# Kernel optimization log

Measured on AMD Instinct MI355X. Metric: run time of the kernel, lower is better.

The kernel has to match this reference:

```python
import math
import jax, jax.numpy as jnp
from jax import lax
import numpy as np

D_MODEL = 1024
BATCH = 16
SEQ = 256
DEPTH = 4
DEC_BATCH = 4
DEC_SEQ = 2048
PAST_LEN = 512

GRID_W = 64
HEAD_DIM = 64
GROUP_W = D_MODEL // 4
N_HEADS_GRP = GROUP_W // HEAD_DIM
DA_SUB = HEAD_DIM // 2
CONV_K = 3
MLA_Q_RANK = 256
MLA_KV_RANK = 128
MLA_NOPE = 64
MLA_ROPE = 32
MLA_V = 64
MLA_SCALE = (MLA_NOPE + MLA_ROPE) ** -0.5
NA_WIN_H = 8
NA_WIN_W = 16
NA_COL_BLOCK = 16
NA_BAND_W = 2 * NA_WIN_W
ROPE_BASE = 10000.0
Q_BLOCK = 128
EPS = 1e-6
NEG_INF = -1e30
IN_SIZES = (GROUP_W,) * 8 + (MLA_Q_RANK, MLA_KV_RANK, MLA_ROPE, GROUP_W) + (GROUP_W,) * 4
D_IN = sum(IN_SIZES)


def rms_norm(x, g):
    xf = x.astype(jnp.float32)
    y = xf * lax.rsqrt(jnp.mean(xf * xf, axis=-1, keepdims=True) + EPS)
    return (y * g.astype(jnp.float32)).astype(x.dtype)


def adaln(cvec, w, b):
    m = jax.nn.silu(cvec) @ w + b
    return jnp.split(m, 3, axis=-1)


def in_projection(x, shift, scale, norm_g, w_in):
    h = rms_norm(x, norm_g) * (1.0 + scale) + shift
    u = h @ w_in
    parts, off = [], 0
    for n in IN_SIZES:
        parts.append(u[..., off:off + n])
        off += n
    return parts


def out_projection(ys, zs, w_out):
    y = jnp.concatenate([yb * jax.nn.silu(z) for yb, z in zip(ys, zs)], axis=-1)
    return y @ w_out


def axial_rope_tables(T, rot_dim):
    t = jnp.arange(T)
    rows = (t // GRID_W).astype(jnp.float32)
    cols = (t % GRID_W).astype(jnp.float32)
    half = rot_dim // 2
    inv = 1.0 / (ROPE_BASE ** (jnp.arange(0, half, 2, dtype=jnp.float32) / half))
    ar = rows[:, None] * inv
    ac = cols[:, None] * inv
    ang = jnp.concatenate([ar, ar, ac, ac], axis=-1)
    return jnp.cos(ang), jnp.sin(ang)


def apply_axial_rope(x, cos, sin):
    T, R = cos.shape
    q4 = R // 4
    xs = x.reshape(*x.shape[:-1], 2, 2, q4)
    rot = jnp.stack([-xs[..., 1, :], xs[..., 0, :]], axis=-2).reshape(x.shape)
    bshape = (1, T) + (1,) * (x.ndim - 3) + (R,)
    out = x.astype(jnp.float32) * cos.reshape(bshape) + rot.astype(jnp.float32) * sin.reshape(bshape)
    return out.astype(x.dtype)


def map_query_blocks(fn, *qs):
    bsz, S = qs[0].shape[:2]
    nb = S // Q_BLOCK
    blocks = tuple(jnp.swapaxes(q.reshape(bsz, nb, Q_BLOCK, *q.shape[2:]), 0, 1) for q in qs)
    out = lax.map(lambda blk: fn(*blk), blocks)
    out = jnp.swapaxes(out, 0, 1)
    return out.reshape(bsz, S, *out.shape[3:])


def dense_attend(q, k, v, scale):
    s = jnp.einsum('bqhd,bkhd->bhqk', q, k).astype(jnp.float32) * scale
    p = jax.nn.softmax(s, axis=-1)
    return jnp.einsum('bhqk,bkhe->bqhe', p.astype(v.dtype), v)


def diff_lambda(lam_vecs, lam_init):
    lv = lam_vecs.astype(jnp.float32)
    return jnp.exp(jnp.sum(lv[0] * lv[1])) - jnp.exp(jnp.sum(lv[2] * lv[3])) + lam_init


def diff_attend(q, k, v, lam, lam_init, subln_g):
    s = jnp.einsum('bqhcd,bkhcd->bchqk', q, k).astype(jnp.float32) * (DA_SUB ** -0.5)
    p = jax.nn.softmax(s, axis=-1)
    attn = p[:, 0] - lam * p[:, 1]
    o = jnp.einsum('bhqk,bkhe->bqhe', attn.astype(v.dtype), v)
    return rms_norm(o, subln_g) * (1.0 - lam_init)


def short_conv(u, w):
    return lax.conv_general_dilated(
        u, w[:, None, :], window_strides=(1,), padding=[(CONV_K // 2, CONV_K // 2)],
        dimension_numbers=('NWC', 'WIO', 'NWC'), feature_group_count=u.shape[-1])


def mla_compress(cq, ckv, p):
    bsz, T = cq.shape[:2]
    q = (rms_norm(cq, p['mla_q_norm_g']) @ p['mla_w_uq']).reshape(bsz, T, N_HEADS_GRP, MLA_NOPE + MLA_ROPE)
    return q[..., :MLA_NOPE], q[..., MLA_NOPE:], rms_norm(ckv, p['mla_kv_norm_g'])


def mla_expand(ckv_n, w_ukv):
    bsz, K = ckv_n.shape[:2]
    kv = (ckv_n @ w_ukv).reshape(bsz, K, N_HEADS_GRP, MLA_NOPE + MLA_V)
    return kv[..., :MLA_NOPE], kv[..., MLA_NOPE:]


def mla_attend(qn, qp, kn, kp, v):
    s = (jnp.einsum('bqhd,bkhd->bhqk', qn, kn)
         + jnp.einsum('bqhr,bkr->bhqk', qp, kp)).astype(jnp.float32) * MLA_SCALE
    p = jax.nn.softmax(s, axis=-1)
    return jnp.einsum('bhqk,bkhe->bqhe', p.astype(v.dtype), v)


def neighbourhood_attend(q, k, v, ctx_k, ctx_v, rpb):
    bsz, T, H, d = q.shape
    rows = T // GRID_W
    wr = min(NA_WIN_H, rows)
    ncb = GRID_W // NA_COL_BLOCK
    r = np.arange(rows)
    row_idx = np.clip(r - wr // 2, 0, rows - wr)[:, None] + np.arange(wr)
    j = np.arange(ncb)
    band_start = np.clip(j * NA_COL_BLOCK - NA_WIN_W // 2, 0, GRID_W - NA_BAND_W)
    col_idx = band_start[:, None] + np.arange(NA_BAND_W)
    qcol = j[:, None] * NA_COL_BLOCK + np.arange(NA_COL_BLOCK)
    win_start = np.clip(qcol - NA_WIN_W // 2, 0, GRID_W - NA_WIN_W)
    col_mask = ((col_idx[:, None, :] >= win_start[:, :, None])
                & (col_idx[:, None, :] < win_start[:, :, None] + NA_WIN_W))
    dy = row_idx - r[:, None] + NA_WIN_H - 1
    dx = np.clip(col_idx[:, None, :] - qcol[:, :, None] + NA_WIN_W - 1, 0, 2 * NA_WIN_W - 2)
    bias = rpb[:, dy[:, None, None, :, None], dx[None, :, :, None, :]].astype(jnp.float32)
    bias = jnp.where(col_mask[None, None, :, :, None, :], bias, NEG_INF)
    bias = bias.transpose(1, 2, 0, 3, 4, 5).reshape(rows, ncb, H, NA_COL_BLOCK, wr * NA_BAND_W)

    qg = q.reshape(bsz, rows, ncb, NA_COL_BLOCK, H, d)
    ri = row_idx[:, None, :, None]
    ci = col_idx[None, :, None, :]

    def gather_band(a):
        g = a.reshape(bsz, rows, GRID_W, H, d)[:, ri, ci]
        return g.transpose(0, 1, 2, 5, 3, 4, 6).reshape(bsz, rows, ncb, H, wr * NA_BAND_W, d)

    kb = gather_band(k)
    vb = gather_band(v)
    scale = d ** -0.5
    s_loc = jnp.einsum('brjqhd,brjhkd->brjhqk', qg, kb).astype(jnp.float32) * scale + bias[None]
    s_ctx = jnp.einsum('brjqhd,blhd->brjhql', qg, ctx_k).astype(jnp.float32) * scale
    p = jax.nn.softmax(jnp.concatenate([s_loc, s_ctx], axis=-1), axis=-1)
    k_loc = wr * NA_BAND_W
    o = (jnp.einsum('brjhqk,brjhkd->brjqhd', p[..., :k_loc].astype(v.dtype), vb)
         + jnp.einsum('brjhql,blhd->brjqhd', p[..., k_loc:].astype(v.dtype), ctx_v))
    return o.reshape(bsz, T, H, d)


def context_layer(x, mod, p, lam_init):
    bsz, L, _ = x.shape
    H = N_HEADS_GRP
    shift, scale, gate = mod
    (aq, ak, av, az, bb, bc, bh, bz, cq, ckv, ckpe, cz, dq, dk, dv, dz) = in_projection(
        x, shift, scale, p['norm_g'], p['w_in'])
    aq = aq.reshape(bsz, L, H, 2, DA_SUB)
    ak = ak.reshape(bsz, L, H, 2, DA_SUB)
    av = av.reshape(bsz, L, H, HEAD_DIM)
    lam = diff_lambda(p['da_lambda'], lam_init)
    ya = map_query_blocks(lambda qb: diff_attend(qb, ak, av, lam, lam_init, p['da_subln_g']), aq)
    yb = bb * short_conv(bc * bh, p['conv_w'])
    qn, qp, ckv_n = mla_compress(cq, ckv, p)
    kn, vc = mla_expand(ckv_n, p['mla_w_ukv'])
    yc = map_query_blocks(lambda a, b: mla_attend(a, b, kn, ckpe, vc), qn, qp)
    dq = dq.reshape(bsz, L, H, HEAD_DIM)
    dk = dk.reshape(bsz, L, H, HEAD_DIM)
    dv = dv.reshape(bsz, L, H, HEAD_DIM)
    yd = map_query_blocks(lambda qb: dense_attend(qb, dk, dv, HEAD_DIM ** -0.5), dq)
    y = out_projection([ya.reshape(bsz, L, GROUP_W), yb, yc.reshape(bsz, L, GROUP_W), yd.reshape(bsz, L, GROUP_W)],
                       [az, bz, cz, dz], p['w_out'])
    x = x + gate * y
    return x, (ak.reshape(bsz, L, H, HEAD_DIM), av, ckv_n, ckpe, dk, dv)


def latent_layer(x, mod, p, lam_init, ctx):
    bsz, T, _ = x.shape
    H = N_HEADS_GRP
    ctx_ak, ctx_av, ctx_ckv, ctx_kpe, ctx_dk, ctx_dv = ctx
    L = ctx_ak.shape[1]
    shift, scale, gate = mod
    (aq, ak, av, az, bb, bc, bh, bz, cq, ckv, ckpe, cz, dq, dk, dv, dz) = in_projection(
        x, shift, scale, p['norm_g'], p['w_in'])
    cos_a, sin_a = axial_rope_tables(T, DA_SUB)
    aq = apply_axial_rope(aq.reshape(bsz, T, H, 2, DA_SUB), cos_a, sin_a)
    ak = apply_axial_rope(ak.reshape(bsz, T, H, 2, DA_SUB), cos_a, sin_a)
    k_all = jnp.concatenate([ctx_ak.reshape(bsz, L, H, 2, DA_SUB), ak], axis=1)
    v_all = jnp.concatenate([ctx_av, av.reshape(bsz, T, H, HEAD_DIM)], axis=1)
    lam = diff_lambda(p['da_lambda'], lam_init)
    ya = map_query_blocks(lambda qb: diff_attend(qb, k_all, v_all, lam, lam_init, p['da_subln_g']), aq)
    yb = bb * short_conv(bc * bh, p['conv_w'])
    cos_c, sin_c = axial_rope_tables(T, MLA_ROPE)
    qn, qp, ckv_n = mla_compress(cq, ckv, p)
    qp = apply_axial_rope(qp, cos_c, sin_c)
    kp_all = jnp.concatenate([ctx_kpe, apply_axial_rope(ckpe, cos_c, sin_c)], axis=1)
    kn, vc = mla_expand(jnp.concatenate([ctx_ckv, ckv_n], axis=1), p['mla_w_ukv'])
    yc = map_query_blocks(lambda a, b: mla_attend(a, b, kn, kp_all, vc), qn, qp)
    yd = neighbourhood_attend(dq.reshape(bsz, T, H, HEAD_DIM), dk.reshape(bsz, T, H, HEAD_DIM),
                              dv.reshape(bsz, T, H, HEAD_DIM), ctx_dk, ctx_dv, p['na_rpb'])
    y = out_projection([ya.reshape(bsz, T, GROUP_W), yb, yc.reshape(bsz, T, GROUP_W), yd.reshape(bsz, T, GROUP_W)],
                       [az, bz, cz, dz], p['w_out'])
    return x + gate * y


def setup_inputs(seed: int = 0) -> dict:
    key = jax.random.key(seed)
    ks = jax.random.split(key, 24)
    H = N_HEADS_GRP

    def nrm(k, shape, s):
        return jax.random.normal(k, shape, jnp.float32) * s

    return {
        'x_prompt': nrm(ks[0], (BATCH, SEQ, D_MODEL), 1.0),
        'x_sample': nrm(ks[1], (DEC_BATCH, DEC_SEQ, D_MODEL), 1.0),
        'cache_a_k': nrm(ks[2], (DEC_BATCH, DEPTH, PAST_LEN, H, HEAD_DIM), 1.0),
        'cache_a_v': nrm(ks[3], (DEC_BATCH, DEPTH, PAST_LEN, H, HEAD_DIM), 1.0),
        'cache_c_kv': nrm(ks[4], (DEC_BATCH, DEPTH, PAST_LEN, MLA_KV_RANK), 1.0),
# ... rest of the reference not shown
```

## Files before the change

kernel.hip:

```cpp
#include <hip/hip_runtime.h>
#include <hip/hip_cooperative_groups.h>
#include <stdint.h>
#include <stdio.h>
namespace cg = cooperative_groups;

#ifndef MEGA
#define MEGA 1
#endif
#ifndef FUSE_N
#define FUSE_N 0
#endif
#ifndef REPEAT_MASK
#define REPEAT_MASK 0
#endif

#define DI __device__ __forceinline__
#define LAS __attribute__((address_space(3)))
#define GAS __attribute__((address_space(1)))
typedef unsigned short bf16_t;
typedef short bf16x8 __attribute__((ext_vector_type(8)));
typedef short s16x4 __attribute__((ext_vector_type(4)));
typedef float f32x16 __attribute__((ext_vector_type(16)));
typedef float f32x4 __attribute__((ext_vector_type(4)));
typedef float f32x2 __attribute__((ext_vector_type(2)));
// ... 454 lines not shown
#pragma unroll
            for (int i = 0; i < 4; ++i) a += v[q][i][0] * v[q][i][0] + v[q][i][1] * v[q][i][1] + v[q][i][2] * v[q][i][2] + v[q][i][3] * v[q][i][3];
            ss[q] = a;
        }
#pragma unroll
        for (int o = 32; o >= 1; o >>= 1) {
#pragma unroll
            for (int q = 0; q < 4; ++q) ss[q] += shx(ss[q], o);
        }
#pragma unroll
        for (int q = 0; q < 4; ++q) {
            const float r = rsqrtf(ss[q] * (1.f / 1024.f) + eps_());
#pragma unroll
            for (int i = 0; i < 4; ++i) {
                const f32x4 o = v[q][i] * r * ca[i] + cb[i];
                u32x2 wv = {pk2(o[0], o[1]), pk2(o[2], o[3])};
                *(u32x2*)(H + (size_t)(r4 + q) * DM + lane * 4 + 256 * i) = wv;
            }
        }
    }
}
DI void phaseN(const Params& P, int layer) { phaseN_rows(P, layer, bidx() * 32, NTOK, gridDim.x * 32); }
DI void phaseFinal_rows(const Params& P, int row0, int rend, int rstep) {
    const int lane = tidx() & 63, w = tidx() >> 6;
    const float* g = P.in[23];
    f32x4 cg[4];
#pragma unroll
    for (int i = 0; i < 4; ++i) cg[i] = *(const f32x4*)(g + lane * 4 + 256 * i);
    for (int rb = row0; rb < rend; rb += rstep) {
        const int r4 = rb + 4 * w;
        f32x4 v[4][4];
#pragma unroll
        for (int q = 0; q < 4; ++q) {
            const float* x = P.out + (size_t)(r4 + q) * DM;
#pragma unroll
            for (int i = 0; i < 4; ++i) v[q][i] = *(const f32x4*)(x + lane * 4 + 256 * i);
        }
        float ss[4];
#pragma unroll
        for (int q = 0; q < 4; ++q) {
            float a = 0.f;
#pragma unroll
            for (int i = 0; i < 4; ++i) a += v[q][i][0] * v[q][i][0] + v[q][i][1] * v[q][i][1] + v[q][i][2] * v[q][i][2] + v[q][i][3] * v[q][i][3];
            ss[q] = a;
        }
#pragma unroll
        for (int o = 32; o >= 1; o >>= 1) {
#pragma unroll
            for (int q = 0; q < 4; ++q) ss[q] += shx(ss[q], o);
        }
#pragma unroll
        for (int q = 0; q < 4; ++q) {
            const float r = rsqrtf(ss[q] * (1.f / 1024.f) + eps_());
#pragma unroll
            for (int i = 0; i < 4; ++i) *(f32x4*)(P.out + (size_t)(r4 + q) * DM + lane * 4 + 256 * i) = v[q][i] * r * cg[i];
        }
    }
}

namespace pg8 {
#define PG8_LAS __attribute__((address_space(3)))
typedef unsigned short bf16_t;
typedef short bf16x8 __attribute__((ext_vector_type(8)));
typedef float f32x4 __attribute__((ext_vector_type(4)));
typedef unsigned u32x4 __attribute__((ext_vector_type(4)));
constexpr int BM = 256, BK = 64, HALF = 128, HTB = HALF * BK * 2  , STAGE_BYTES = 8 * HTB, NXCD = 8, WGM = 8;

__host__ __device__ __forceinline__ int lds_byte(int r, int c) { const int st = (r >> 4) * 2 + (c >> 5), rr = r & 15, cc = c & 31, ob = rr * 64 + cc * 2; return st * 1024 + (ob ^ (((ob >> 9) & 1) << 5)); }
__host__ __device__ __forceinline__ void stage_rc(int b, int& R, int& C) { const int st = b / 1024, sb = b % 1024, swz = sb ^ (((sb >> 9) & 1) << 5); R = (st >> 1) * 16 + swz / 64; C = (st & 1) * 32 + (swz % 64) / 2; }
// ... 256 lines not shown
                        if (lat) rope8(v, t, fq); else sf8t(out + O_SKPE + srow * 32 + fq2 * 8, v, bsrc);
                        bf16_t* kr = KC + (size_t)r2 * KCS + 64 + fq2 * 8;
                        const u32x4 w = pack8t(v, bsrc);
#pragma unroll
                        for (int h = 0; h < 4; ++h) *(u32x4*)(kr + h * 160) = w;
                    }
                    asm volatile("" ::: "memory");
                }
        }
    }
    template <int BJ>
    DI void half(const pg8::f32x4 (&acc)[2][2][4][2], const pg8::Unit& u, int wr, int wc, int fr, int fq) const {
        const int c32 = u.pn * 8 + BJ * 4 + wc;
        if (c32 < 8) rows<0, BJ>(acc, u, wr, wc, fr, fq, c32);
        else if (c32 < 16) rows<1, BJ>(acc, u, wr, wc, fr, fq, c32);
        else if (c32 < 24) rows<2, BJ>(acc, u, wr, wc, fr, fq, c32);
        else if (c32 < 32 || (c32 >= 56 && c32 < 64) || (c32 >= 76 && c32 < 84) || (c32 >= 108 && c32 < 116)) rows<3, BJ>(acc, u, wr, wc, fr, fq, c32);
        else if (c32 < 56) rows<4, BJ>(acc, u, wr, wc, fr, fq, c32);
        else if (c32 < 72) rows<5, BJ>(acc, u, wr, wc, fr, fq, c32);
        else if (c32 < 76) rows<6, BJ>(acc, u, wr, wc, fr, fq, c32);
        else if (c32 < 92) rows<7, BJ>(acc, u, wr, wc, fr, fq, c32);
        else if (c32 < 100) rows<8, BJ>(acc, u, wr, wc, fr, fq, c32);
        else if (c32 < 108) rows<9, BJ>(acc, u, wr, wc, fr, fq, c32);
        else if (c32 == 116) rows<10, BJ>(acc, u, wr, wc, fr, fq, c32);
    }
    DI void operator()(const pg8::f32x4 (&acc)[2][2][4][2], const pg8::Unit& u, int wr, int wc, int fr, int fq) const {
        asm volatile("" : "+v"(fr), "+v"(fq));
        half<0>(acc, u, wr, wc, fr, fq);
        half<1>(acc, u, wr, wc, fr, fq);
    }
};


DI void store16_wt(void* p, f32x4 v) { asm volatile("global_store_dwordx4 %0, %1, off sc1\n\ts_nop 1" :: "v"(p), "v"(v)); }
DI void dep_signal(unsigned* ctr) {
    asm volatile("s_waitcnt vmcnt(0)" ::: "memory");
    __syncthreads();
    if (tidx() == 0) (void)__hip_atomic_fetch_add(ctr, 1u, __ATOMIC_RELAXED, __HIP_MEMORY_SCOPE_AGENT);
}
DI void dep_wait(unsigned* ctr, unsigned target) {
    if (tidx() == 0) {
        unsigned sp = 0;
        while (__hip_atomic_load(ctr, __ATOMIC_RELAXED, __HIP_MEMORY_SCOPE_AGENT) < target) {
            __builtin_amdgcn_s_sleep(2);
            if (++sp > (1u << 22)) break;
        }
        __builtin_amdgcn_fence(__ATOMIC_ACQUIRE, "agent");
        asm volatile("s_waitcnt vmcnt(0)" ::: "memory");
    }
    __syncthreads();
}

struct EpiP3G {
    static constexpr bool PERM = true, AFTER_DRAIN = false;
    const Params* pp; int layer;
    DI void operator()(const pg8::f32x4 (&acc)[2][2][4][2], const pg8::Unit& u, int wr, int wc, int fr, int fq) const {
        asm volatile("" : "+v"(fr), "+v"(fq));
        const float* const x0c = pp->in[0]; const float* const x0l = pp->in[1]; float* const out = pp->out; const float* const mod = (const float*)(pp->ws + WS_MOD);
        const int mi = (u.pm < 16) ? 0 : 1 + ((u.pm - 16) >> 3);
        const float* gate = mod + (size_t)(layer * 5 + mi) * 3072 + 2048;
#pragma unroll
        for (int bj = 0; bj < 2; ++bj) {
            const int c8 = u.pn * 256 + bj * 128 + wc * 32 + fq * 8;
            const f32x4 g0 = *(const f32x4*)(gate + c8), g1 = *(const f32x4*)(gate + c8 + 4);
#pragma unroll
            for (int ai = 0; ai < 2; ++ai)
#pragma unroll
                for (int m = 0; m < 4; ++m) {
                    const int r = u.pm * 256 + ai * 128 + wr * 64 + m * 16 + fr;
                    bf16_t* const xb = (bf16_t*)(pp->ws + WS_XB) + (size_t)r * DM + c8;
                    f32x4 a, b;
                    if (layer == 0) {
                        const float* xin = (r < NCTX) ? x0c + (size_t)r * DM : x0l + (size_t)(r - NCTX) * DM;
                        a = *(const f32x4*)(xin + c8); b = *(const f32x4*)(xin + c8 + 4);
                    } else {
                        const u32x4 xv = *(const u32x4*)xb;
                        a = (f32x4){bf2f(xv[0] & 0xffffu), bf2f(xv[0] >> 16), bf2f(xv[1] & 0xffffu), bf2f(xv[1] >> 16)};
                        b = (f32x4){bf2f(xv[2] & 0xffffu), bf2f(xv[2] >> 16), bf2f(xv[3] & 0xffffu), bf2f(xv[3] >> 16)};
                    }
                    a = a + g0 * acc[ai][bj][m][0]; b = b + g1 * acc[ai][bj][m][1];
                    if (layer + 1 < DEPTH) {
                        u32x4 wv = {pk2(a[0], a[1]), pk2(a[2], a[3]), pk2(b[0], b[1]), pk2(b[2], b[3])};
                        *(u32x4*)xb = wv;
                    } else {
                        *(f32x4*)(out + (size_t)r * DM + c8) = a;
                        *(f32x4*)(out + (size_t)r * DM + c8 + 4) = b;
                    }
                }
        }
    }
};

struct ARowPlain { const bf16_t* base; int ld; DI const bf16_t* row(int m) const { return base + (size_t)m * ld; } };

struct EpiP1 {
    bf16_t* U; bf16_t* KC; float* SSQ; const float* rope; float* out; const float* gkv; int l;
    DI void operator()(int m, int c32, float* v) const {
        const bool lat = (m >= NCTX);
        const int t = (m - NCTX) & 2047;
        const size_t srow = lat ? 0 : ((size_t)((m >> 8) * 4 + l) * 256 + (m & 255));
        bf16_t* urow = U + (size_t)m * USTR + c32 * 32;
        if (c32 < 8) {
            if (lat) rope32(v, rope, t);
#pragma unroll
            for (int j = 0; j < 32; ++j) v[j] *= SC_A;
            store_bf16x32(urow, v);
        } else if (c32 < 16) {
            if (lat) rope32(v, rope, t); else store_f32x32(out + O_SAK + srow * 256 + (c32 - 8) * 32, v);
            store_bf16x32(urow, v);
        } else if (c32 < 24) {
            if (!lat) store_f32x32(out + O_SAV + srow * 256 + (c32 - 16) * 32, v);
            store_bf16x32(urow, v);
        } else if (c32 < 32 || (c32 >= 56 && c32 < 64) || (c32 >= 76 && c32 < 84) || (c32 >= 108 && c32 < 116)) {
#pragma unroll
            for (int j = 0; j < 32; ++j) v[j] = siluf(v[j]);
            store_bf16x32(urow, v);
        } else if (c32 < 56) {
            store_bf16x32(urow, v);
        } else if (c32 < 72) {
            float ss = 0.f;
#pragma unroll
// ... 95 lines not shown
                        }
#pragma unroll
                        for (int j = 0; j < 8; ++j) v[j] *= SC_C;
                        EpiP1G::st8(QC + (size_t)r * 384 + c32 * 32 + fq * 8, v);
                        asm volatile("" ::: "memory");
                    }
            }
        }
    }
};
struct EpiKVG {
    static constexpr bool PERM = true, AFTER_DRAIN = false;
    bf16_t* dst0;
    DI void operator()(const pg8::f32x4 (&acc)[2][2][4][2], const pg8::Unit& u, int wr, int wc, int fr, int fq) const {
        asm volatile("" : "+v"(fr), "+v"(fq));
#pragma unroll
        for (int bj = 0; bj < 2; ++bj) {
            const int c32 = u.pn * 8 + bj * 4 + wc, head = c32 >> 2, part = c32 & 3;
            const int coff = head * 160 + (part < 2 ? part * 32 : 96 + (part - 2) * 32) + fq * 8;
#pragma unroll
            for (int ai = 0; ai < 2; ++ai)
#pragma unroll
                for (int m = 0; m < 4; ++m) {
                    const int rl = ai * 128 + wr * 64 + m * 16 + fr;
                    float v[8];
#pragma unroll
                    for (int j = 0; j < 4; ++j) { v[j] = acc[ai][bj][m][0][j]; v[4 + j] = acc[ai][bj][m][1][j]; }
                    EpiP1G::st8(dst0 + (size_t)rl * KCS + coff, v);
                }
        }
    }
};
struct PQUnit {
    int pm, pn;
    DI bool next(int i, pg8::Unit& u) const { if (i) return false; u.pm = pm; u.pn = pn; return true; }
    DI void a_ready(const pg8::Unit&) const {}
    DI void done(const pg8::Unit&) const {}
};
constexpr int NP1B_UNITS = 208;
DI void phaseP1(const Params& P, LAS unsigned char* lds, int layer, int phase_id) {
    unsigned* dep = (unsigned*)(P.ws + WS_CTL) + CW_DEP + 64 * phase_id;
    ((LAS f32x2*)(lds + EpiP1G::ROPE_LDS))[tidx()] = ((const f32x2*)(P.ws + WS_ROPE))[tidx()];
    __syncthreads();
    {
        pg8::Gemm g{(const bf16_t*)(P.ws + WS_H), (const bf16_t*)(P.ws + WS_WIN) + (size_t)layer * NPADW * 1024, NTOK, NPADW, 1024, 0};
        P1Order S{(int)gridDim.x, bidx(), dep};
        EpiP1G E{&P, layer, (LAS float*)(lds + 131072)};
        pg8::gemm_phase<EpiP1G, P1Order, true, true>(lds, g, S, E);
    }
    unsigned* qctr = (unsigned*)(P.ws + WS_CTL) + CW_QUEUE + 64 * phase_id;
    LAS volatile int* sitem = (LAS volatile int*)(lds + LDS_CTLOFF + 16);
    const bf16_t* U = (const bf16_t*)(P.ws + WS_U);
    for (;;) {
        if (tidx() == 0) *sitem = (int)atomicAdd(qctr, 1u);
        __syncthreads();
        const int c = *sitem;
        __syncthreads();
        if (c >= NP1B_UNITS) break;
        if (c < 96) {
            const int pm = c >> 1;
            dep_wait(dep + pm, 2u);
            pg8::Gemm g{U + (size_t)pm * 256 * USTR + U_CQ, (const bf16_t*)(P.ws + WS_WUQ) + (size_t)layer * 384 * 256, 256, 512, 256, USTR};
            OneUnit S{c & 1};
            EpiQG E{&P, pm * 256, (LAS const float*)(lds + EpiP1G::ROPE_LDS)};
            pg8::gemm_phase<EpiQG, OneUnit, true, false>(lds, g, S, E);
        } else {
            const bf16_t* A; bf16_t* dst; int lda;
            if (c < 192) {
                const int pm = (c - 96) >> 1;
                dep_wait(dep + pm, 2u);
// ... 61 lines not shown
    constexpr int NKK = DQK / 16;
    constexpr int KSTR = DQK * 2 + 16;
    constexpr int NKC = DQK / 8;
    constexpr int NKL = (64 * NKC + NT - 1) / NT;
    constexpr int KBUF = 64 * KSTR;
    constexpr int VOFF = 2 * 64 * 208;
    constexpr int BOFF = VOFF + 16384;
    constexpr float THR = 6.f;
    const int tid = tidx(), lane = tid & 63, r32 = lane & 31, hh = lane >> 5;
    const int w = __builtin_amdgcn_readfirstlane(tid >> 6);

    const bool nawin = (MODE == 2) && (d.rpb != nullptr);
    auto tokmap = [&](int q) { return nawin ? ((2 * (w >> 2) + (q >> 4)) * 64 + (w & 3) * 16 + (q & 15)) : (w * 32 + q); };
    bf16x8 qf[NKK];
    {
        const bf16_t* qrow = d.q + (size_t)tokmap(r32) * d.qs + hh * 8;
#pragma unroll
        for (int kk = 0; kk < NKK; ++kk) qf[kk] = *(const bf16x8*)(qrow + kk * 16);
    }
    const bool has_bias = nawin;
    if (MODE == 2 && has_bias) {
        LAS float* bt = (LAS float*)(lds + BOFF);
        for (int idx = tid; idx < 15 * 31; idx += NT) bt[(idx / 31) * 32 + (idx % 31)] = d.rpb[idx] * LOG2E;
    }
    float m[NMAP], l[NMAP];
    f32x16 o[NMAP][2];
#pragma unroll
    for (int mp = 0; mp < NMAP; ++mp) {
        m[mp] = NEGBIG; l[mp] = 0.f;
#pragma unroll
        for (int i = 0; i < 16; ++i) { o[mp][0][i] = 0.f; o[mp][1][i] = 0.f; }
    }
    u32x4 kregA[NKL], vregA, kregB[NKL], vregB;
    auto load_tile = [&](int t, u32x4 (&kr)[NKL], u32x4& vr) {
        const bool s0 = t < d.nt0;
        const int tt = s0 ? t : t - d.nt0;
        const int ks = s0 ? d.ks0 : d.ks1, vs = s0 ? d.vs0 : d.vs1;
        const bf16_t* kb = (s0 ? d.k0 : d.k1) + (size_t)tt * 64 * ks;
        const bf16_t* vb = (s0 ? d.v0 : d.v1) + (size_t)tt * 64 * vs;
#pragma unroll
        for (int i = 0; i < NKL; ++i) { const int c = tid + NT * i, row = c / NKC, ch = c % NKC; if (c < 64 * NKC) kr[i] = *(const u32x4*)(kb + (size_t)row * ks + ch * 8); }
        { const int row = tid >> 3, ch = tid & 7; vr = *(const u32x4*)(vb + (size_t)row * vs + ch * 8); }
    };
    auto store_tile = [&](int buf, const u32x4 (&kr)[NKL], const u32x4& vr) {
        LAS unsigned char* kd = lds + buf * KBUF;
        LAS unsigned char* vd = lds + VOFF + buf * 8192;
#pragma unroll
        for (int i = 0; i < NKL; ++i) { const int c = tid + NT * i, row = c / NKC, ch = c % NKC; if (c < 64 * NKC) *(LAS u32x4*)(kd + row * KSTR + ch * 16) = kr[i]; }
        { const int row = tid >> 3, ch = tid & 7; *(LAS u32x4*)(vd + row * 128 + ((ch * 16) ^ (((row >> 1) & 1) << 6))) = vr; }
    };
    const int q4 = (lane & 15) >> 2, p4 = lane & 3, g16 = (lane >> 4) & 1, xs = (q4 >> 1) & 1;
    const int vlane = (4 * hh + q4) * 128 + g16 * 32 + p4 * 8;
    const int rqA = d.qrow0 + 2 * (w >> 2);
    const int rstA = min(max(rqA - 4, 0), 24), rstB = min(max(rqA - 3, 0), 24);
    const int cst = min(max((w & 3) * 16 - 8, 0), 32);

    auto tile_body = [&](int t, int cur) {
        {
            LAS const unsigned char* kb = lds + cur * KBUF;
            LAS const unsigned char* vb = lds + VOFF + cur * 8192;
            bf16x8 kf[2][NKK];
#pragma unroll
            for (int sub = 0; sub < 2; ++sub)
#pragma unroll
                for (int kk = 0; kk < NKK; ++kk) kf[sub][kk] = *(LAS const bf16x8*)(kb + (sub * 32 + r32) * KSTR + kk * 32 + hh * 16);
            bf16x8 vfr[2][2][2];
            auto vread = [&](int sub, int st, int dvb) {
                LAS const unsigned char* va = vb + vlane + (sub * 32 + st * 16) * 128 + ((dvb ^ xs) * 64);
                const s16x4 lo = __builtin_bit_cast(s16x4, __builtin_amdgcn_ds_read_tr16_b64_v4i16((LAS s16x4*)(va)));
                const s16x4 hi = __builtin_bit_cast(s16x4, __builtin_amdgcn_ds_read_tr16_b64_v4i16((LAS s16x4*)(va + 8 * 128)));
                const bf16x8 vf = {lo[0], lo[1], lo[2], lo[3], hi[0], hi[1], hi[2], hi[3]};
                return vf;
            };
#pragma unroll
            for (int st = 0; st < 2; ++st)
// ... 26 lines not shown
                            ps0 += p0; ps1 += p1; ps2 += p2; ps3 += p3;
                        }
                    l[mp] += (ps0 + ps1) + (ps2 + ps3);
                } else {
                float mx = s[0][0];
#pragma unroll
                for (int i = 1; i < 16; ++i) mx = fmaxf(mx, s[0][i]);
#pragma unroll
                for (int i = 0; i < 16; ++i) mx = fmaxf(mx, s[1][i]);
                mx = half_swap_max(mx);
                const float mnew = fmaxf(m[mp], mx);
                if (__any((mnew - m[mp]) > THR)) {
                    const float alpha = __builtin_amdgcn_exp2f(m[mp] - mnew);
#pragma unroll
                    for (int i = 0; i < 16; ++i) { o[mp][0][i] *= alpha; o[mp][1][i] *= alpha; }
                    l[mp] *= alpha;
                    m[mp] = mnew;
                }
                float ps = 0.f;
#pragma unroll
                for (int sub = 0; sub < 2; ++sub)
#pragma unroll
                    for (int i = 0; i < 16; ++i) { const float p = __builtin_amdgcn_exp2f(s[sub][i] - m[mp]); s[sub][i] = p; ps += p; }
                l[mp] += ps;
                }
#pragma unroll
                for (int sub = 0; sub < 2; ++sub)
#pragma unroll
                    for (int st = 0; st < 2; ++st) {
                        u32x4 pw = {pk2(s[sub][8 * st], s[sub][8 * st + 1]), pk2(s[sub][8 * st + 2], s[sub][8 * st + 3]),
                                    pk2(s[sub][8 * st + 4], s[sub][8 * st + 5]), pk2(s[sub][8 * st + 6], s[sub][8 * st + 7])};
                        pf[mp][sub][st] = __builtin_bit_cast(bf16x8, pw);
                    }
            }
#pragma unroll
            for (int st = 0; st < 2; ++st)
#pragma unroll
                for (int dvb = 0; dvb < 2; ++dvb) vfr[1][st][dvb] = vread(1, st, dvb);
#pragma unroll
            for (int sub = 0; sub < 2; ++sub)
#pragma unroll
                for (int st = 0; st < 2; ++st)
#pragma unroll
                    for (int dvb = 0; dvb < 2; ++dvb) {
#pragma unroll
                        for (int mp = 0; mp < NMAP; ++mp) o[mp][dvb] = __builtin_amdgcn_mfma_f32_32x32x16_bf16(vfr[sub][st][dvb], pf[mp][sub][st], o[mp][dvb], 0, 0, 0);
                    }
        }
    };
    auto local_body = [&](int t, int cur) {
        const int krow = d.rs + (t - d.nt0);
        if (krow >= rstA && krow < rstB + 8) {
            LAS const unsigned char* kb = lds + cur * KBUF;
            LAS const unsigned char* vb = lds + VOFF + cur * 8192;
            bf16x8 kf1[NKK];
#pragma unroll
            for (int kk = 0; kk < NKK; ++kk) kf1[kk] = *(LAS const bf16x8*)(kb + (cst + r32) * KSTR + kk * 32 + hh * 16);
            bf16x8 vf1[2][2];
#pragma unroll
            for (int st = 0; st < 2; ++st)
#pragma unroll
                for (int dvb = 0; dvb < 2; ++dvb) {
                    LAS const unsigned char* va = vb + vlane + (cst + st * 16) * 128 + ((dvb ^ xs) * 64);
                    const s16x4 lo = __builtin_bit_cast(s16x4, __builtin_amdgcn_ds_read_tr16_b64_v4i16((LAS s16x4*)(va)));
                    const s16x4 hi = __builtin_bit_cast(s16x4, __builtin_amdgcn_ds_read_tr16_b64_v4i16((LAS s16x4*)(va + 8 * 128)));
                    vf1[st][dvb] = (bf16x8){lo[0], lo[1], lo[2], lo[3], hi[0], hi[1], hi[2], hi[3]};
                }
            __builtin_amdgcn_sched_barrier(0);
            f32x16 s1;
#pragma unroll
            for (int i = 0; i < 16; ++i) s1[i] = 0.f;
#pragma unroll
            for (int kk = 0; kk < NKK; ++kk) s1 = __builtin_amdgcn_mfma_f32_32x32x16_bf16(kf1[kk], qf[kk], s1, 0, 0, 0);
            {
                const int rql = rqA + (r32 >> 4), qcl = (w & 3) * 16 + (r32 & 15);
                const int rstl = min(max(rql - 4, 0), 24), wstl = min(max(qcl - 8, 0), 48);
                const bool rowok = (krow >= rstl) && (krow < rstl + 8);
                int kofs = rowok ? (cst + 4 * hh - wstl) : 4096;
                int bidx = (rowok ? (krow - rql + 7) : 0) * 32 + cst + 4 * hh - qcl + 15;
                asm volatile("" : "+v"(kofs), "+v"(bidx));
// ... 258 lines not shown
        } else if (kind == 1) { if (!attn_unit<1, true>(d, lds, ctr, pend)) attn_unit<1, false>(d, lds, nullptr, nullptr); }
        else { if (!attn_unit<2, true>(d, lds, ctr, pend)) attn_unit<2, false>(d, lds, nullptr, nullptr); }
        pend = dep + panel;
    }
    return first_tail;
}

DI void phaseP2_tail(LAS unsigned char* lds, int layer, int phase_id, int item) {
#ifdef __HIP_DEVICE_COMPILE__
    typedef __attribute__((address_space(4))) const Params* KArgPtr;
    KArgPtr pp_ = (KArgPtr)__builtin_amdgcn_kernarg_segment_ptr();
    asm volatile("" : "+s"(pp_));
    Params P;
    __builtin_memcpy(&P, pp_, sizeof(Params));
#else
    Params P{};
#endif
    unsigned* ctr = (unsigned*)(P.ws + WS_CTL) + CW_QUEUE + 64 * phase_id;
    unsigned* dep = (unsigned*)(P.ws + WS_CTL) + CW_DEP + 64 * (phase_id & 31);
    LAS volatile int* sitem = (LAS volatile int*)(lds + LDS_CTLOFF + 16);
    const int nitems = P2_ITEMS + (layer + 1 < DEPTH ? LP_TOTAL : 0);
    for (;;) {
        if (item >= nitems) break;
        if (item >= P2_ITEMS) {
            int nx = 0;
            if (tidx() == 0) nx = (int)atomicAdd(ctr, 1u);
            layer_prep_item(P, lds, layer + 1, item - P2_ITEMS);
            __syncthreads();
            if (tidx() == 0) *sitem = nx;
        } else {
            const int idx = item - P2_ATT, pmi = idx >> 2, pm = pmi < 32 ? 16 + pmi : pmi - 32;
            dep_wait(dep + pm, 13u);
            pg8::Gemm g{(const bf16_t*)(P.ws + WS_YG), (const bf16_t*)(P.ws + WS_WOUT) + (size_t)layer * 1024 * 1024, NTOK, 1024, 1024, 0};
            PQUnit S{pm, idx & 3};
            EpiP3G E{&P, layer};
            pg8::gemm_phase<EpiP3G, PQUnit, true, true>(lds, g, S, E);
            if (tidx() == 0) *sitem = (int)atomicAdd(ctr, 1u);
        }
        __syncthreads();
        item = *sitem;
        __syncthreads();
    }
}

DI void phaseP3(const Params& P, LAS unsigned char* lds, int layer, int phase_id) {
    pg8::Gemm g{(const bf16_t*)(P.ws + WS_YG), (const bf16_t*)(P.ws + WS_WOUT) + (size_t)layer * 1024 * 1024, NTOK, 1024, 1024, 0};
    pg8::StaticOrder S; S.init(NTOK, 1024, (int)gridDim.x, bidx());
    EpiP3G E{&P, layer};
    pg8::gemm_phase<EpiP3G, pg8::StaticOrder, true, true>(lds, g, S, E);
    pg8::Unit u;
    if (!S.next(0, u) && layer + 1 < DEPTH) {
        const int nidle = (int)gridDim.x - 192;
        for (int it = bidx() - 192; it < LP_TOTAL; it += nidle) layer_prep_item(P, lds, layer + 1, it);
    }
    if (FUSE_N && S.next(0, u)) {
        unsigned* cnt = (unsigned*)(P.ws + WS_CTL) + CW_DEP + 64 * phase_id + u.pm;
        dep_signal(cnt);
        dep_wait(cnt, 4u);
        const int r0 = u.pm * 256 + u.pn * 64;
        if (layer + 1 < DEPTH) phaseN_rows(P, layer + 1, r0, r0 + 64, 32);
        else phaseFinal_rows(P, r0, r0 + 64, 32);
    }
}

#define XB_TMO      128
#define XB_XCNT(j)  (256  + 64 * (j))
#define XB_XSUB(j)  (1280 + 64 * (j))
// ... 57 lines not shown
constexpr int CW_BAR = 8192;

__global__ void __launch_bounds__(NT, 2) hybrid_fwd(Params P0_) {
    extern __shared__ __attribute__((aligned(16))) unsigned char smem[];
    LAS unsigned char* lds = (LAS unsigned char*)smem;
#if MEGA
    volatile LAS unsigned* xst = (volatile LAS unsigned*)(lds + LDS_CTLOFF);
    if (tidx() == 0) { xst[0] = 0u; xst[1] = 0u; }
    __syncthreads();
    const XcdBarrier xbar = xcd_barrier_post((unsigned*)(P0_.ws + WS_CTL) + CW_BAR, xst);
#endif
    for (int phc = P0_.ph_lo; phc < P0_.ph_hi; ++phc) {
        int ph = phc;
        asm volatile("" : "+s"(ph));
#ifdef __HIP_DEVICE_COMPILE__
        typedef __attribute__((address_space(4))) const Params* KArgPtr;
        KArgPtr pp_ = (KArgPtr)__builtin_amdgcn_kernarg_segment_ptr();
        asm volatile("" : "+s"(pp_));
        Params P;
        __builtin_memcpy(&P, pp_, sizeof(Params));
#else
        const Params P = P0_;
#endif
#ifdef REPEAT
        for (int rep = 0; rep < 2; ++rep) {
#else
        const int rep = 0;
        {
#endif
            bool again = false;
            if (ph == 0) {
                phase0(P, lds);
                dep_wait((unsigned*)(P.ws + WS_CTL) + CW_DEP, 48u);
                phaseN(P, 0);
            }
            else if (ph == 1) { }
            else {
                const int layer = (ph - 2) / 3, sub = (ph - 2) % 3;
                if (sub == 0) { phaseP1(P, lds, layer, ph); }
                else if (sub == 1) { const int ft = phaseP2(P, lds, layer, ph + 32 * rep); phaseP2_tail(lds, layer, ph + 32 * rep, ft); again = (REPEAT_MASK & 16) != 0; }
                else {
                    if (layer + 1 < DEPTH) phaseN(P, layer + 1); else phaseFinal_rows(P, bidx() * 32, NTOK, gridDim.x * 32);
                }
            }
#ifdef REPEAT
            if (!again || rep == 1) break;
            xcd_barrier(xbar);
#endif
        }
#if MEGA
        if (ph + 1 < P0_.ph_hi && ph != 1) xcd_barrier(xbar);
#ifdef DOUBLE_BAR
        if (ph + 1 < P0_.ph_hi) xcd_barrier(xbar);
#endif
#endif
    }
}

extern "C" void kernel_launch(void* const* d_in, const int* in_sizes, int n_in, void* d_out, int out_size, void* d_ws, size_t ws_size, hipStream_t stream) {
    static int grid_blocks = 0;
    if (grid_blocks == 0) {
        if (n_in != 24 || ws_size < WS_END) { fprintf(stderr, "kernel_launch: unexpected inputs (n_in %d, ws %zu)\n", n_in, ws_size); grid_blocks = -1; return; }
        int dev = 0, cus = 0, per_cu = 0;
        hipGetDevice(&dev);
        hipDeviceGetAttribute(&cus, hipDeviceAttributeMultiprocessorCount, dev);
        hipFuncSetAttribute((const void*)hybrid_fwd, hipFuncAttributeMaxDynamicSharedMemorySize, LDS_BYTES);
        hipOccupancyMaxActiveBlocksPerMultiprocessor(&per_cu, (const void*)hybrid_fwd, NT, LDS_BYTES);
        if (per_cu < 1) { fprintf(stderr, "kernel_launch: occupancy query says %d blocks per CU\n", per_cu); per_cu = 1; }
        if (per_cu > 1) per_cu = 1;
        grid_blocks = cus * per_cu;
        (void)hipGetLastError();
    }
    if (grid_blocks < 0) return;
    hipMemsetAsync((char*)d_ws + WS_CTL, 0, 65536, stream);
    Params p{};
    for (int i = 0; i < 24; ++i) p.in[i] = (const float*)d_in[i];
    p.out = (float*)d_out;
    p.ws = (unsigned char*)d_ws;
#if MEGA
    p.ph_lo = 0; p.ph_hi = NPHASE;
    void* args[] = {&p};
    hipError_t e = hipLaunchCooperativeKernel((const void*)hybrid_fwd, dim3(grid_blocks), dim3(NT), args, LDS_BYTES, stream);
    if (e != hipSuccess) fprintf(stderr, "cooperative launch failed: %s (grid %d)\n", hipGetErrorString(e), grid_blocks);
#else
// ... 7 lines not shown
```

Measured before the change: 1.126 ms.

## Overlap final norm with last output GEMM via per-tile dependency counters

The last layer's output-projection epilogue now writes the residual as bf16 into the workspace with write-through stores and signals per-row-block counters, and the final RMSNorm runs as a work queue that waits on those counters instead of a global barrier. The epilogue batches its residual loads ahead of the math, attention tile loads use precomputed byte offsets, the PV MFMAs for the first sub-tile are interleaved earlier, and phase-0 row order is reversed. This removes one grid-wide barrier and some address arithmetic, but the final residual now passes through bf16, which costs accuracy, and the spin-waits add risk.

```diff
diff --git a/kernel.hip b/kernel.hip
--- a/kernel.hip
+++ b/kernel.hip
@@ -510,9 +510,12 @@
         f32x4 v[4][4];
 #pragma unroll
         for (int q = 0; q < 4; ++q) {
-            const float* x = P.out + (size_t)(r4 + q) * DM;
-#pragma unroll
-            for (int i = 0; i < 4; ++i) v[q][i] = *(const f32x4*)(x + lane * 4 + 256 * i);
+            const bf16_t* x = (const bf16_t*)(P.ws + WS_XB) + (size_t)(r4 + q) * DM;
+#pragma unroll
+            for (int i = 0; i < 4; ++i) {
+                const u32x2 xv = *(const u32x2*)(x + lane * 4 + 256 * i);
+                v[q][i] = (f32x4){bf2f(xv[0] & 0xffffu), bf2f(xv[0] >> 16), bf2f(xv[1] & 0xffffu), bf2f(xv[1] >> 16)};
+            }
         }
         float ss[4];
 #pragma unroll
@@ -835,6 +838,7 @@
 };
 
 
+DI void store16_wt(void* p, u32x4 v) { asm volatile("global_store_dwordx4 %0, %1, off sc1\n\ts_nop 1" :: "v"(p), "v"(v)); }
 DI void store16_wt(void* p, f32x4 v) { asm volatile("global_store_dwordx4 %0, %1, off sc1\n\ts_nop 1" :: "v"(p), "v"(v)); }
 DI void dep_signal(unsigned* ctr) {
     asm volatile("s_waitcnt vmcnt(0)" ::: "memory");
@@ -862,34 +866,47 @@
         const float* const x0c = pp->in[0]; const float* const x0l = pp->in[1]; float* const out = pp->out; const float* const mod = (const float*)(pp->ws + WS_MOD);
         const int mi = (u.pm < 16) ? 0 : 1 + ((u.pm - 16) >> 3);
         const float* gate = mod + (size_t)(layer * 5 + mi) * 3072 + 2048;
+        const int rbase = u.pm * 256 + wr * 64 + fr;
+        bf16_t* const XBp = (bf16_t*)(pp->ws + WS_XB);
 #pragma unroll
         for (int bj = 0; bj < 2; ++bj) {
             const int c8 = u.pn * 256 + bj * 128 + wc * 32 + fq * 8;
             const f32x4 g0 = *(const f32x4*)(gate + c8), g1 = *(const f32x4*)(gate + c8 + 4);
-#pragma unroll
-            for (int ai = 0; ai < 2; ++ai)
-#pragma unroll
-                for (int m = 0; m < 4; ++m) {
-                    const int r = u.pm * 256 + ai * 128 + wr * 64 + m * 16 + fr;
-                    bf16_t* const xb = (bf16_t*)(pp->ws + WS_XB) + (size_t)r * DM + c8;
-                    f32x4 a, b;
-                    if (layer == 0) {
-                        const float* xin = (r < NCTX) ? x0c + (size_t)r * DM : x0l + (size_t)(r - NCTX) * DM;
-                        a = *(const f32x4*)(xin + c8); b = *(const f32x4*)(xin + c8 + 4);
-                    } else {
-                        const u32x4 xv = *(const u32x4*)xb;
-                        a = (f32x4){bf2f(xv[0] & 0xffffu), bf2f(xv[0] >> 16), bf2f(xv[1] & 0xffffu), bf2f(xv[1] >> 16)};
-                        b = (f32x4){bf2f(xv[2] & 0xffffu), bf2f(xv[2] >> 16), bf2f(xv[3] & 0xffffu), bf2f(xv[3] >> 16)};
+            if (layer == 0) {
+                const float* xin0 = (u.pm < 16) ? x0c + (size_t)rbase * DM : x0l + (size_t)(rbase - NCTX) * DM;
+                f32x4 xa[2][4], xq[2][4];
+#pragma unroll
+                for (int ai = 0; ai < 2; ++ai)
+#pragma unroll
+                    for (int m = 0; m < 4; ++m) { const float* xp = xin0 + (size_t)(ai * 128 + m * 16) * DM + c8; xa[ai][m] = *(const f32x4*)xp; xq[ai][m] = *(const f32x4*)(xp + 4); }
+#pragma unroll
+                for (int ai = 0; ai < 2; ++ai)
+#pragma unroll
+                    for (int m = 0; m < 4; ++m) {
+                        const f32x4 a = xa[ai][m] + g0 * acc[ai][bj][m][0], b = xq[ai][m] + g1 * acc[ai][bj][m][1];
+                        u32x4 wv = {pk2(a[0], a[1]), pk2(a[2], a[3]), pk2(b[0], b[1]), pk2(b[2], b[3])};
+                        *(u32x4*)(XBp + (size_t)(rbase + ai * 128 + m * 16) * DM + c8) = wv;
                     }
-                    a = a + g0 * acc[ai][bj][m][0]; b = b + g1 * acc[ai][bj][m][1];
-                    if (layer + 1 < DEPTH) {
+            } else {
+                u32x4 xv[2][4];
+#pragma unroll
+                for (int ai = 0; ai < 2; ++ai)
+#pragma unroll
+                    for (int m = 0; m < 4; ++m) xv[ai][m] = *(const u32x4*)(XBp + (size_t)(rbase + ai * 128 + m * 16) * DM + c8);
+#pragma unroll
+                for (int ai = 0; ai < 2; ++ai)
+#pragma unroll
+                    for (int m = 0; m < 4; ++m) {
+                        const u32x4 w4 = xv[ai][m];
+                        f32x4 a = {bf2f(w4[0] & 0xffffu), bf2f(w4[0] >> 16), bf2f(w4[1] & 0xffffu), bf2f(w4[1] >> 16)};
+                        f32x4 b = {bf2f(w4[2] & 0xffffu), bf2f(w4[2] >> 16), bf2f(w4[3] & 0xffffu), bf2f(w4[3] >> 16)};
+                        a = a + g0 * acc[ai][bj][m][0]; b = b + g1 * acc[ai][bj][m][1];
+                        const size_t ro = (size_t)(rbase + ai * 128 + m * 16) * DM + c8;
                         u32x4 wv = {pk2(a[0], a[1]), pk2(a[2], a[3]), pk2(b[0], b[1]), pk2(b[2], b[3])};
-                        *(u32x4*)xb = wv;
-                    } else {
-                        *(f32x4*)(out + (size_t)r * DM + c8) = a;
-                        *(f32x4*)(out + (size_t)r * DM + c8 + 4) = b;
+                        if (layer + 1 < DEPTH) *(u32x4*)(XBp + ro) = wv;
+                        else store16_wt(XBp + ro, wv);
                     }
-                }
+            }
         }
     }
 };
@@ -1051,10 +1068,16 @@
     }
 };
 struct PQUnit {
-    int pm, pn;
+    int pm, pn; unsigned* sig;
     DI bool next(int i, pg8::Unit& u) const { if (i) return false; u.pm = pm; u.pn = pn; return true; }
     DI void a_ready(const pg8::Unit&) const {}
-    DI void done(const pg8::Unit&) const {}
+    DI void done(const pg8::Unit& u) const {
+        if (sig != nullptr) {
+            asm volatile("s_waitcnt vmcnt(0)" ::: "memory");
+            __builtin_amdgcn_s_barrier();
+            if (tidx() == 0) (void)__hip_atomic_fetch_add(sig + u.pm, 1u, __ATOMIC_RELAXED, __HIP_MEMORY_SCOPE_AGENT);
+        }
+    }
 };
 constexpr int NP1B_UNITS = 208;
 DI void phaseP1(const Params& P, LAS unsigned char* lds, int layer, int phase_id) {
@@ -1182,15 +1205,24 @@
         for (int i = 0; i < 16; ++i) { o[mp][0][i] = 0.f; o[mp][1][i] = 0.f; }
     }
     u32x4 kregA[NKL], vregA, kregB[NKL], vregB;
+    unsigned koff0[NKL], koff1[NKL], voff0, voff1;
+#pragma unroll
+    for (int i = 0; i < NKL; ++i) { const int c = tid + NT * i; const unsigned row = (unsigned)c / NKC, ch = (unsigned)c % NKC; koff0[i] = row * (unsigned)(d.ks0 * 2) + ch * 16u; koff1[i] = row * (unsigned)(d.ks1 * 2) + ch * 16u; }
+    { const unsigned row = (unsigned)tid >> 3, ch = (unsigned)tid & 7u; voff0 = row * (unsigned)(d.vs0 * 2) + ch * 16u; voff1 = row * (unsigned)(d.vs1 * 2) + ch * 16u; }
     auto load_tile = [&](int t, u32x4 (&kr)[NKL], u32x4& vr) {
         const bool s0 = t < d.nt0;
         const int tt = s0 ? t : t - d.nt0;
-        const int ks = s0 ? d.ks0 : d.ks1, vs = s0 ? d.vs0 : d.vs1;
-        const bf16_t* kb = (s0 ? d.k0 : d.k1) + (size_t)tt * 64 * ks;
-        const bf16_t* vb = (s0 ? d.v0 : d.v1) + (size_t)tt * 64 * vs;
-#pragma unroll
-        for (int i = 0; i < NKL; ++i) { const int c = tid + NT * i, row = c / NKC, ch = c % NKC; if (c < 64 * NKC) kr[i] = *(const u32x4*)(kb + (size_t)row * ks + ch * 8); }
-        { const int row = tid >> 3, ch = tid & 7; vr = *(const u32x4*)(vb + (size_t)row * vs + ch * 8); }
+        const unsigned ks2 = (unsigned)(s0 ? d.ks0 : d.ks1) * 2u, vs2 = (unsigned)(s0 ? d.vs0 : d.vs1) * 2u;
+        const char* kb = (const char*)(s0 ? d.k0 : d.k1) + (size_t)tt * 64 * ks2;
+        const char* vb = (const char*)(s0 ? d.v0 : d.v1) + (size_t)tt * 64 * vs2;
+        if (t == d.nt0) {
+#pragma unroll
+            for (int i = 0; i < NKL; ++i) koff0[i] = koff1[i];
+            voff0 = voff1;
+        }
+#pragma unroll
+        for (int i = 0; i < NKL; ++i) { const int c = tid + NT * i; asm("" : "+v"(koff0[i])); if (c < 64 * NKC) kr[i] = *(const u32x4*)(kb + koff0[i]); }
+        { asm("" : "+v"(voff0)); vr = *(const u32x4*)(vb + voff0); }
     };
     auto store_tile = [&](int buf, const u32x4 (&kr)[NKL], const u32x4& vr) {
         LAS unsigned char* kd = lds + buf * KBUF;
@@ -1283,20 +1315,22 @@
                                     pk2(s[sub][8 * st + 4], s[sub][8 * st + 5]), pk2(s[sub][8 * st + 6], s[sub][8 * st + 7])};
                         pf[mp][sub][st] = __builtin_bit_cast(bf16x8, pw);
                     }
+#pragma unroll
+                for (int st = 0; st < 2; ++st)
+#pragma unroll
+                    for (int dvb = 0; dvb < 2; ++dvb) o[mp][dvb] = __builtin_amdgcn_mfma_f32_32x32x16_bf16(vfr[0][st][dvb], pf[mp][0][st], o[mp][dvb], 0, 0, 0);
             }
 #pragma unroll
             for (int st = 0; st < 2; ++st)
 #pragma unroll
                 for (int dvb = 0; dvb < 2; ++dvb) vfr[1][st][dvb] = vread(1, st, dvb);
 #pragma unroll
-            for (int sub = 0; sub < 2; ++sub)
-#pragma unroll
-                for (int st = 0; st < 2; ++st)
-#pragma unroll
-                    for (int dvb = 0; dvb < 2; ++dvb) {
-#pragma unroll
-                        for (int mp = 0; mp < NMAP; ++mp) o[mp][dvb] = __builtin_amdgcn_mfma_f32_32x32x16_bf16(vfr[sub][st][dvb], pf[mp][sub][st], o[mp][dvb], 0, 0, 0);
-                    }
+            for (int st = 0; st < 2; ++st)
+#pragma unroll
+                for (int dvb = 0; dvb < 2; ++dvb) {
+#pragma unroll
+                    for (int mp = 0; mp < NMAP; ++mp) o[mp][dvb] = __builtin_amdgcn_mfma_f32_32x32x16_bf16(vfr[1][st][dvb], pf[mp][1][st], o[mp][dvb], 0, 0, 0);
+                }
         }
     };
     auto local_body = [&](int t, int cur) {
@@ -1621,7 +1655,9 @@
             const int idx = item - P2_ATT, pmi = idx >> 2, pm = pmi < 32 ? 16 + pmi : pmi - 32;
             dep_wait(dep + pm, 13u);
             pg8::Gemm g{(const bf16_t*)(P.ws + WS_YG), (const bf16_t*)(P.ws + WS_WOUT) + (size_t)layer * 1024 * 1024, NTOK, 1024, 1024, 0};
-            PQUnit S{pm, idx & 3};
+            unsigned* sig = (unsigned*)(P.ws + WS_CTL) + CW_DEP + 64 * ((phase_id & 31) + 1);
+            if (layer + 1 < DEPTH) sig = nullptr;
+            PQUnit S{pm, idx & 3, sig};
             EpiP3G E{&P, layer};
             pg8::gemm_phase<EpiP3G, PQUnit, true, true>(lds, g, S, E);
             if (tidx() == 0) *sitem = (int)atomicAdd(ctr, 1u);
@@ -1745,7 +1781,7 @@
             if (ph == 0) {
                 phase0(P, lds);
                 dep_wait((unsigned*)(P.ws + WS_CTL) + CW_DEP, 48u);
-                phaseN(P, 0);
+                phaseN_rows(P, 0, ((int)gridDim.x - 1 - bidx()) * 32, NTOK, gridDim.x * 32);
             }
             else if (ph == 1) { }
             else {
@@ -1753,7 +1789,25 @@
                 if (sub == 0) { phaseP1(P, lds, layer, ph); }
                 else if (sub == 1) { const int ft = phaseP2(P, lds, layer, ph + 32 * rep); phaseP2_tail(lds, layer, ph + 32 * rep, ft); again = (REPEAT_MASK & 16) != 0; }
                 else {
-                    if (layer + 1 < DEPTH) phaseN(P, layer + 1); else phaseFinal_rows(P, bidx() * 32, NTOK, gridDim.x * 32);
+                    if (layer + 1 < DEPTH) phaseN(P, layer + 1);
+                    else {
+                        unsigned* ndep = (unsigned*)(P.ws + WS_CTL) + CW_DEP + 64 * ph;
+                        unsigned* fq = (unsigned*)(P.ws + WS_CTL) + CW_QUEUE + 64 * ph;
+                        LAS volatile int* sitem = (LAS volatile int*)(lds + LDS_CTLOFF + 16);
+                        if (tidx() == 0) *sitem = (int)atomicAdd(fq, 1u);
+                        for (;;) {
+                            __syncthreads();
+                            const int q = *sitem;
+                            __syncthreads();
+                            if (q >= NTOK / 32) break;
+                            int nx = 0;
+                            if (tidx() == 0) nx = (int)atomicAdd(fq, 1u);
+                            const int pmi = q >> 3, pm = pmi < 32 ? 16 + pmi : pmi - 32, r0 = pm * 256 + (q & 7) * 32;
+                            dep_wait(ndep + pm, 4u);
+                            phaseFinal_rows(P, r0, r0 + 32, 32);
+                            if (tidx() == 0) *sitem = nx;
+                        }
+                    }
                 }
             }
 #ifdef REPEAT
@@ -1762,7 +1816,7 @@
 #endif
         }
 #if MEGA
-        if (ph + 1 < P0_.ph_hi && ph != 1) xcd_barrier(xbar);
+        if (ph + 1 < P0_.ph_hi && ph != 1 && ph != NPHASE - 2) xcd_barrier(xbar);
 #ifdef DOUBLE_BAR
         if (ph + 1 < P0_.ph_hi) xcd_barrier(xbar);
 #endif
```

New measurement: 1.085 ms. -3.7%, faster.
